# Performance work log

Hardware: AMD Instinct MI355X
Metric: run time of the kernel (lower is better)

The kernel has to match this reference:

```python
"""Two layers of a bidirectional hybrid encoder trunk with Hymba-style parallel head groups.

Each layer: RMSNorm -> ONE combined input projection whose columns are partitioned among
three token mixers (multi-scale centred pooling, bidirectional order-2 Hyena long
convolution, chunked gMLP spatial gating) -> outputs concatenated over head groups ->
ONE output projection -> residual add; then RMSNorm -> gated MLP with a centred depthwise
conv (width 3) between up-projection and activation -> residual add. Final RMSNorm.

Input  x: (BATCH, SEQ, D_MODEL) float32
Output  : (BATCH, SEQ, D_MODEL)
"""
import math
import jax, jax.numpy as jnp
from jax import lax
import numpy as np

D_MODEL = 2048
BATCH = 2
SEQ = 4096
DEPTH = 2

D_MIX = D_MODEL
D_POOL = D_MIX // 4
D_HYENA = 3 * D_MIX // 8
D_GMLP = D_MIX - D_POOL - D_HYENA
POOL_WINDOWS = (2, 4, 8, 16)
N_POOL_GROUPS = len(POOL_WINDOWS)
POOL_GROUP_DIM = D_POOL // N_POOL_GROUPS
FILTER_BANDS = 16
FILTER_EMB = 1 + 2 * FILTER_BANDS
FILTER_HIDDEN = 64
DECAY_TARGET = 1e-2
FAST_DECAY_PCT = 0.3
SLOW_DECAY_PCT = 1.5
CHUNK = 128
GMLP_HEAD_DIM = 128
N_GMLP_HEADS = D_GMLP // GMLP_HEAD_DIM
D_IN_PROJ = D_POOL + 3 * D_HYENA + 2 * D_GMLP
D_FF = 5632
CONV_WIDTH = 3
RMS_EPS = 1e-6
LN_EPS = 1e-5


def rmsnorm(x, g):
    xf = x.astype(jnp.float32)
    y = xf * lax.rsqrt(jnp.mean(xf * xf, axis=-1, keepdims=True) + RMS_EPS)
    return (y * g.astype(jnp.float32)).astype(x.dtype)


def layernorm(x, g, b):
    xf = x.astype(jnp.float32)
    mu = jnp.mean(xf, axis=-1, keepdims=True)
    var = jnp.mean(jnp.square(xf - mu), axis=-1, keepdims=True)
    y = (xf - mu) * lax.rsqrt(var + LN_EPS)
    return (y * g.astype(jnp.float32) + b.astype(jnp.float32)).astype(x.dtype)


def dwconv3(x, w, b):
    """Centred depthwise conv over positions, width 3, zero padding. x (B,L,C), w (3,C), b (C)."""
    L = x.shape[1]
    xp = jnp.pad(x, ((0, 0), (1, 1), (0, 0)))
    return xp[:, :L] * w[0] + xp[:, 1:L + 1] * w[1] + xp[:, 2:] * w[2] + b


def multiscale_pool_mixer(xa, w_pool, b_pool, scale):
    """Mixer A. xa (B,L,D_POOL): 4 channel groups, centred mean over windows 2/4/8/16
    (cumulative-sum form, count excludes padding) minus token, per-group linear, per-channel scale."""
    B, L, _ = xa.shape
    xf = xa.reshape(B, L, N_POOL_GROUPS, POOL_GROUP_DIM).astype(jnp.float32)
    csum = jnp.concatenate([jnp.zeros_like(xf[:, :1]), jnp.cumsum(xf, axis=1)], axis=1)
    t = np.arange(L)
    pooled = []
    for g, w in enumerate(POOL_WINDOWS):
        lo = np.maximum(t - w // 2, 0)
        hi = np.minimum(t + w // 2 - 1, L - 1)
        cnt = (hi - lo + 1).astype(np.float32)
        s = csum[:, hi + 1, g] - csum[:, lo, g]
        pooled.append(s / cnt[None, :, None])
    pooled = jnp.stack(pooled, axis=2)
    diff = (pooled - xf).astype(xa.dtype)
    y = jnp.einsum('blgc,gcd->blgd', diff, w_pool) + b_pool
    return y.reshape(B, L, D_POOL) * scale


def filter_features(L):
    """Positions 0..L-1 -> (L, FILTER_EMB) features [t, cos, -sin] and t in [0,1] (L,1)."""
    t = jnp.linspace(0.0, 1.0, L, dtype=jnp.float32)[:, None]
    w = 2.0 * math.pi * jnp.arange(L, dtype=jnp.float32)[:, None] / L
    f = jnp.linspace(1e-4, FILTER_BANDS - 1, FILTER_BANDS, dtype=jnp.float32)[None, :]
    return jnp.concatenate([t, jnp.cos(f * w), -jnp.sin(f * w)], axis=-1), t


def implicit_filters(feat, t, w1, b1, fr1, w2, b2, fr2, w3):
    """Small sine-activated FFN over positional features times exponential-decay window.
    Returns forward-lag and backward-lag filters, each (L, D_HYENA), float32."""
    f32 = lambda a: a.astype(jnp.float32)
    h = jnp.sin(f32(fr1) * (feat @ f32(w1) + f32(b1)))
    h = jnp.sin(f32(fr2) * (h @ f32(w2) + f32(b2)))
    h = h @ f32(w3)
    deltas = jnp.linspace(math.log(DECAY_TARGET) / SLOW_DECAY_PCT,
                          math.log(DECAY_TARGET) / FAST_DECAY_PCT, D_HYENA, dtype=jnp.float32)
    decay = jnp.exp(-t * jnp.abs(deltas)[None, :])
    return h[:, :D_HYENA] * decay, h[:, D_HYENA:] * decay


def bidirectional_fftconv(z, h_fwd, h_bwd):
    """y[t] = sum_{s<=t} h_fwd[t-s] z[s] + sum_{s>t} h_bwd[s-t] z[s], via FFT of size 2L."""
    B, L, C = z.shape
    k = jnp.concatenate([h_fwd, jnp.zeros((1, C), h_fwd.dtype), h_bwd[:0:-1]], axis=0)
    k_f = jnp.fft.rfft(k, n=2 * L, axis=0)
    z_f = jnp.fft.rfft(z.astype(jnp.float32), n=2 * L, axis=1)
    return jnp.fft.irfft(z_f * k_f[None], n=2 * L, axis=1)[:, :L]


def hyena_mixer(xb, short_w, short_b, h_fwd, h_bwd, d_skip):
    """Mixer B (order 2): x0 * (h * (x1 * v) + D * (x1 * v)) with width-3 convolved projections."""
    xs = dwconv3(xb, short_w, short_b)
    x0, x1, v = jnp.split(xs, 3, axis=-1)
    z = x1 * v
    y = bidirectional_fftconv(z, h_fwd, h_bwd).astype(z.dtype) + d_skip * z
    return x0 * y


def chunked_spatial_gating(xc, ln_g, ln_b, w_s, b_s):
    """Mixer C: gelu -> split u,v -> LayerNorm(v) -> per-head 128x128 position mixing within
    chunks of 128 positions (full, bidirectional) plus bias -> u * gate."""
    B, L, _ = xc.shape
    z = jax.nn.gelu(xc)
    u, v = jnp.split(z, 2, axis=-1)
    v = layernorm(v, ln_g, ln_b).reshape(B, L // CHUNK, CHUNK, N_GMLP_HEADS, GMLP_HEAD_DIM)
    g = jnp.einsum('bnpec,eqp->bnqec', v, w_s) + b_s.T[:, :, None]
    return u * g.reshape(B, L, D_GMLP)


def setup_inputs(seed: int = 0) -> dict:
    key = jax.random.key(seed)
    ks = jax.random.split(key, 27)
    nrm = lambda k, shape, s: s * jax.random.normal(k, shape, jnp.float32)
    c = POOL_GROUP_DIM
    return {
        "x": nrm(ks[0], (BATCH, SEQ, D_MODEL), 1.0),
        "norm_mix": 1.0 + nrm(ks[1], (DEPTH, D_MODEL), 0.05),
        "w_in": nrm(ks[2], (DEPTH, D_MODEL, D_IN_PROJ), D_MODEL ** -0.5),
        "pool_w": nrm(ks[3], (DEPTH, N_POOL_GROUPS, c, c), c ** -0.5),
        "pool_b": nrm(ks[4], (DEPTH, N_POOL_GROUPS, c), 0.02),
        "pool_scale": 1.0 + nrm(ks[5], (DEPTH, D_POOL), 0.1),
        "hy_short_w": nrm(ks[6], (DEPTH, CONV_WIDTH, 3 * D_HYENA), 0.5),
        "hy_short_b": nrm(ks[7], (DEPTH, 3 * D_HYENA), 0.02),
        "hy_filt_w1": nrm(ks[8], (DEPTH, FILTER_EMB, FILTER_HIDDEN), FILTER_EMB ** -0.5),
        "hy_filt_b1": nrm(ks[9], (DEPTH, FILTER_HIDDEN), 0.5),
        "hy_filt_freq1": 1.0 + nrm(ks[10], (DEPTH, FILTER_HIDDEN), 0.1),
        "hy_filt_w2": nrm(ks[11], (DEPTH, FILTER_HIDDEN, FILTER_HIDDEN), FILTER_HIDDEN ** -0.5),
        "hy_filt_b2": nrm(ks[12], (DEPTH, FILTER_HIDDEN), 0.5),
        "hy_filt_freq2": 1.0 + nrm(ks[13], (DEPTH, FILTER_HIDDEN), 0.1),
        "hy_filt_w3": nrm(ks[14], (DEPTH, FILTER_HIDDEN, 2 * D_HYENA), 0.005),
        "hy_skip": nrm(ks[15], (DEPTH, D_HYENA), 0.5),
        "gm_ln_g": 1.0 + nrm(ks[16], (DEPTH, D_GMLP), 0.05),
        "gm_ln_b": nrm(ks[17], (DEPTH, D_GMLP), 0.02),
        "gm_w_s": nrm(ks[18], (DEPTH, N_GMLP_HEADS, CHUNK, CHUNK), CHUNK ** -0.5),
        "gm_b_s": 1.0 + nrm(ks[19], (DEPTH, N_GMLP_HEADS, CHUNK), 0.1),
        "w_out": nrm(ks[20], (DEPTH, D_MIX, D_MODEL), D_MIX ** -0.5),
        "norm_ffn": 1.0 + nrm(ks[21], (DEPTH, D_MODEL), 0.05),
        "ffn_w_up": nrm(ks[22], (DEPTH, D_MODEL, 2 * D_FF), D_MODEL ** -0.5),
        "ffn_conv_w": nrm(ks[23], (DEPTH, CONV_WIDTH, 2 * D_FF), 0.5),
        "ffn_conv_b": nrm(ks[24], (DEPTH, 2 * D_FF), 0.02),
        "ffn_w_down": nrm(ks[25], (DEPTH, D_FF, D_MODEL), D_FF ** -0.5),
        "norm_final": 1.0 + nrm(ks[26], (D_MODEL,), 0.05),
    }


def reference(x, norm_mix, w_in, pool_w, pool_b, pool_scale, hy_short_w, hy_short_b,
              hy_filt_w1, hy_filt_b1, hy_filt_freq1, hy_filt_w2, hy_filt_b2, hy_filt_freq2,
              hy_filt_w3, hy_skip, gm_ln_g, gm_ln_b, gm_w_s, gm_b_s, w_out, norm_ffn,
              ffn_w_up, ffn_conv_w, ffn_conv_b, ffn_w_down, norm_final):
    L = x.shape[1]
    feat, t = filter_features(L)
    a_end = D_POOL
    b_end = D_POOL + 3 * D_HYENA
    for i in range(DEPTH):
        h = rmsnorm(x, norm_mix[i])
        p = h @ w_in[i]
        y_a = multiscale_pool_mixer(p[..., :a_end], pool_w[i], pool_b[i], pool_scale[i])
        h_fwd, h_bwd = implicit_filters(feat, t, hy_filt_w1[i], hy_filt_b1[i], hy_filt_freq1[i],
                                        hy_filt_w2[i], hy_filt_b2[i], hy_filt_freq2[i], hy_filt_w3[i])
        y_b = hyena_mixer(p[..., a_end:b_end], hy_short_w[i], hy_short_b[i], h_fwd, h_bwd, hy_skip[i])
        y_c = chunked_spatial_gating(p[..., b_end:], gm_ln_g[i], gm_ln_b[i], gm_w_s[i], gm_b_s[i])
        x = x + jnp.concatenate([y_a, y_b, y_c], axis=-1) @ w_out[i]
        h = rmsnorm(x, norm_ffn[i])
        up = dwconv3(h @ ffn_w_up[i], ffn_conv_w[i], ffn_conv_b[i])
        gate, val = jnp.split(up, 2, axis=-1)
        x = x + (jax.nn.silu(gate) * val) @ ffn_w_down[i]
    return rmsnorm(x, norm_final)
```

## Files before the change

kernel.hip:

```cpp
#include <hip/hip_runtime.h>
#include <hip/hip_cooperative_groups.h>
#include <cstdio>
namespace cg = cooperative_groups;

#define LAS __attribute__((address_space(3)))
typedef unsigned short bf16_t;
typedef short bf16x8 __attribute__((ext_vector_type(8)));
typedef float f32x4 __attribute__((ext_vector_type(4)));
typedef unsigned u32x4 __attribute__((ext_vector_type(4)));
typedef unsigned u32x2 __attribute__((ext_vector_type(2)));

constexpr int D_MODEL = 2048, SEQ = 4096, NTOK = 8192, D_INP = 4352, D_FF = 5632, D_UP = 11264;
constexpr int D_HY = 768, D_GM = 768;
constexpr int COL_HY = 512, COL_GM = 2816;
constexpr int MIX_HY = 512, MIX_GM = 1280;

constexpr size_t SZ_WT_IN = (size_t)D_INP * D_MODEL * 2, SZ_WT_OUT = (size_t)D_MODEL * D_MODEL * 2, SZ_WT_UP = (size_t)D_UP * D_MODEL * 2, SZ_WT_DN = (size_t)D_MODEL * D_FF * 2;
constexpr size_t SZ_POOLWT = 4 * 128 * 128 * 2, SZ_KF = (size_t)768 * 8192 * 8, SZ_H2 = (size_t)4096 * 64 * 4, SZ_STATS = (size_t)NTOK * 2 * 4;
constexpr size_t OFF_WT_IN = 0;
constexpr size_t OFF_WT_OUT = OFF_WT_IN + 2 * SZ_WT_IN;
constexpr size_t OFF_WT_UP = OFF_WT_OUT + 2 * SZ_WT_OUT;
constexpr size_t OFF_WT_DN = OFF_WT_UP + 2 * SZ_WT_UP;
constexpr size_t OFF_POOLWT = OFF_WT_DN + 2 * SZ_WT_DN;
constexpr size_t OFF_KF = OFF_POOLWT + 2 * SZ_POOLWT;
constexpr size_t OFF_H2 = OFF_KF + 2 * SZ_KF;
constexpr size_t OFF_STATS = OFF_H2 + 2 * SZ_H2;
constexpr size_t OFF_XA = OFF_STATS + 2 * SZ_STATS;
constexpr size_t OFF_H = OFF_XA + (size_t)NTOK * D_MODEL * 4;
constexpr size_t OFF_R1 = OFF_H + (size_t)(NTOK + 512) * D_MODEL * 2;
constexpr size_t OFF_P = OFF_R1;
constexpr size_t OFF_MIX = OFF_P + (size_t)NTOK * D_INP * 2;
constexpr size_t OFF_ZT = OFF_MIX + (size_t)NTOK * D_MODEL * 2;
constexpr size_t OFF_X0T = OFF_ZT + (size_t)768 * 8192 * 4;
constexpr size_t OFF_UP = OFF_R1;
constexpr size_t OFF_ACT = OFF_R1 + (size_t)NTOK * D_UP * 2;
constexpr size_t OFF_BAR = OFF_ACT + (size_t)NTOK * D_FF * 2;
constexpr size_t WS_END = OFF_BAR + 16384;
static_assert(OFF_X0T + (size_t)768 * 8192 * 4 <= OFF_ACT, "alias region");

constexpr int LDS_BYTES = 139264;
#ifndef PROBE
#define PROBE 0
#endif
#define REP(k) for (int rep_ = 0; rep_ < ((PROBE == (k)) ? 2 : 1); ++rep_)

struct Params {
    const float* in[27];
    float* out;
    unsigned char* ws;
    int ph_lo, ph_hi;
};
// ... 111 lines not shown
struct EpiBf16 {
    static constexpr bool PERM = true, CONV = false; static constexpr int GAPA = 0;
    bf16_t* O; int ldc;
    __device__ __forceinline__ void operator()(const f32x4 (&acc)[2][2][4][2], const Unit& u, int wr, int wc, int fr, int fq) const {
        const int row0 = u.pm * BM + wr * 64 + fr; const int col0 = u.pn * BM + wc * 32 + 8 * fq;
#pragma unroll
        for (int ai = 0; ai < 2; ++ai)
#pragma unroll
            for (int m = 0; m < 4; ++m) { bf16_t* rowp = O + (size_t)(row0 + ai * HALF + m * 16) * ldc + col0;
#pragma unroll
                for (int bj = 0; bj < 2; ++bj) { const f32x4 v0 = acc[ai][bj][m][0], v1 = acc[ai][bj][m][1];
                    u32x4 w; w.x = cvt_pk_bf16(v0[0], v0[1]); w.y = cvt_pk_bf16(v0[2], v0[3]); w.z = cvt_pk_bf16(v1[0], v1[1]); w.w = cvt_pk_bf16(v1[2], v1[3]);
                    *(u32x4*)(rowp + bj * HALF) = w; } }
    }
};
struct EpiBf16Gm {
    static constexpr bool PERM = true, CONV = false; static constexpr int GAPA = D_MODEL * 2;
    bf16_t* O; int ldc; float* stats;
    __device__ __forceinline__ void operator()(const f32x4 (&acc)[2][2][4][2], const Unit& u, int wr, int wc, int fr, int fq) const {
        const int row0 = u.pm * BM + wr * 64 + fr; const int col0 = u.pn * BM + wc * 32 + 8 * fq;
        const bool act = u.pn >= 11, st = u.pn >= 14;
#pragma unroll
        for (int ai = 0; ai < 2; ++ai)
#pragma unroll
            for (int m = 0; m < 4; ++m) { const int row = row0 + ai * HALF + m * 16; bf16_t* rowp = O + (size_t)row * ldc + col0; float s1 = 0.f, s2 = 0.f;
#pragma unroll
                for (int bj = 0; bj < 2; ++bj) { f32x4 v0 = acc[ai][bj][m][0], v1 = acc[ai][bj][m][1];
                    if (act) {
#pragma unroll
                        for (int j = 0; j < 4; ++j) { v0[j] = gelu_tanh(v0[j]); v1[j] = gelu_tanh(v1[j]); s1 += v0[j] + v1[j]; s2 += v0[j] * v0[j] + v1[j] * v1[j]; } }
                    u32x4 w; w.x = cvt_pk_bf16(v0[0], v0[1]); w.y = cvt_pk_bf16(v0[2], v0[3]); w.z = cvt_pk_bf16(v1[0], v1[1]); w.w = cvt_pk_bf16(v1[2], v1[3]);
                    *(u32x4*)(rowp + bj * HALF) = w; }
                if (st) { s1 += __shfl_xor(s1, 16, 64); s2 += __shfl_xor(s2, 16, 64); s1 += __shfl_xor(s1, 32, 64); s2 += __shfl_xor(s2, 32, 64);
                    if (fq == 0) { atomicAdd(stats + 2 * row, s1); atomicAdd(stats + 2 * row + 1, s2); } } }
    }
};
__device__ __forceinline__ float dpp_ror1(float v) { return __builtin_bit_cast(float, __builtin_amdgcn_mov_dpp(__builtin_bit_cast(int, v), 0x121, 0xf, 0xf, true)); }
__device__ __forceinline__ float dpp_rol1(float v) { return __builtin_bit_cast(float, __builtin_amdgcn_mov_dpp(__builtin_bit_cast(int, v), 0x12F, 0xf, 0xf, true)); }
struct EpiConvAct {
    static constexpr bool PERM = true, CONV = true; static constexpr int GAPA = 0;
    bf16_t* ACT; const float* cw; const float* cb;
    __device__ __forceinline__ void operator()(const f32x4 (&acc)[2][2][4][2], const Unit& u, int wr, int wc, int fr, int fq) const {
        const bool f0 = fr == 0, f15 = fr == 15;
#pragma unroll
        for (int n = 0; n < 2; ++n) {
            const int cg = 128 * u.pn + 32 * wc + 8 * fq + 4 * n;
            f32x4 wg[3], wv[3];
#pragma unroll
            for (int k = 0; k < 3; ++k) { wg[k] = *(const f32x4*)(cw + k * D_UP + cg); wv[k] = *(const f32x4*)(cw + k * D_UP + D_FF + cg); }
            const f32x4 bg = *(const f32x4*)(cb + cg), bv = *(const f32x4*)(cb + D_FF + cg);
#pragma unroll
            for (int ai = 0; ai < 2; ++ai) { const int pbase = 248 * u.pm + 62 * (2 * ai + wr);
                float rpg[4], rpv[4], lcg[4], lcv[4];
#pragma unroll
                for (int j = 0; j < 4; ++j) { rpg[j] = 0.f; rpv[j] = 0.f; lcg[j] = dpp_rol1(acc[ai][0][0][n][j]); lcv[j] = dpp_rol1(acc[ai][1][0][n][j]); }
#pragma unroll
                for (int m = 0; m < 4; ++m) { const int q = 16 * m + fr, pr = pbase + q; const int G = pr - 1 - (pr > 4097 ? 1 : 0);
                    const f32x4 gc = acc[ai][0][m][n], vc = acc[ai][1][m][n]; float o[4];
#pragma unroll
                    for (int j = 0; j < 4; ++j) {
                        const float rg = dpp_ror1(gc[j]), rv = dpp_ror1(vc[j]);
                        const float gp = (m > 0 && f0) ? rpg[j] : rg, vp = (m > 0 && f0) ? rpv[j] : rv;
                        float gn = lcg[j], vn = lcv[j];
                        if (m < 3) { const float a = dpp_rol1(acc[ai][0][m + 1][n][j]), b = dpp_rol1(acc[ai][1][m + 1][n][j]); gn = f15 ? a : gn; vn = f15 ? b : vn; lcg[j] = a; lcv[j] = b; }
                        rpg[j] = rg; rpv[j] = rv;
                        const float ga = __builtin_fmaf(wg[0][j], gp, __builtin_fmaf(wg[1][j], gc[j], __builtin_fmaf(wg[2][j], gn, bg[j])));
                        float va = __builtin_fmaf(wv[2][j], vn, bv[j]); asm volatile("" : "+v"(va));
                        va = __builtin_fmaf(wv[1][j], vc[j], va); asm volatile("" : "+v"(va));
                        va = __builtin_fmaf(wv[0][j], vp, va);
                        o[j] = silu(ga) * va; }
                    if (q >= 1 && q <= 62 && pr >= 1 && pr != 4097 && pr <= 8193) { u32x2 ow; ow.x = cvt_pk_bf16(o[0], o[1]); ow.y = cvt_pk_bf16(o[2], o[3]); *(u32x2*)(ACT + (size_t)G * D_FF + cg) = ow; } } }
        }
    }
};
struct EpiRes {
    static constexpr bool PERM = false, CONV = false; static constexpr int GAPA = 0;
    float* C; const float* R; int ldc;
    __device__ __forceinline__ void operator()(const f32x4 (&acc)[2][2][4][2], const Unit& u, int wr, int wc, int fr, int fq) const {
        const int row0 = u.pm * BM + wr * 64 + fr, col0 = u.pn * BM + wc * 32 + 4 * fq;
#pragma unroll
        for (int ai = 0; ai < 2; ++ai)
#pragma unroll
            for (int m = 0; m < 4; ++m) { const size_t ro = (size_t)(row0 + ai * HALF + m * 16) * ldc + col0;
#pragma unroll
                for (int bj = 0; bj < 2; ++bj)
#pragma unroll
                    for (int n = 0; n < 2; ++n) { const f32x4 r = *(const f32x4*)(R + ro + bj * HALF + n * 16); *(f32x4*)(C + ro + bj * HALF + n * 16) = acc[ai][bj][m][n] + r; } }
    }
};

template <class Epi, class Sched, int KDIM>
__device__ __forceinline__ void gemm_phase(LAS unsigned char* lds, const Gemm g, const Sched& S, const Epi& E) {
    int tid_ = threadIdx.x; asm volatile("" : "+v"(tid_));
    const int tid = tid_, wid = __builtin_amdgcn_readfirstlane(tid >> 6), lane = tid & 63, wr = wid >> 2, wc = wid & 3, fr = lane & 15, fq = lane >> 4;
    constexpr int K = KDIM, nt = K / BK;
    unsigned voffA[2], voffB[2];
#pragma unroll
    for (int i = 0; i < 2; ++i) { int R, C; stage_rc(tid * 16 + i * 8192, R, C); const int Rb = Epi::PERM ? ((R & ~31) + perm32(R & 31)) : R;
        const int Ra = Epi::CONV ? (62 * (R >> 6) + (R & 63)) : R;
        voffA[i] = (unsigned)(Ra * K + C) * 2u; voffB[i] = (unsigned)(Rb * K + C) * 2u; }
    const size_t kstep = (size_t)(BK * 2);
    const size_t hstep = (size_t)HALF * K * 2;
    const size_t tstep = 2 * hstep;
    const size_t hstepA = Epi::CONV ? (size_t)124 * K * 2 : hstep, tstepA = 2 * hstepA;
    const unsigned ldsw = (unsigned)wid * 1024u;
    const int aoff = lds_byte(wr * 64 + fr, fq * 8), boff = lds_byte(wc * 32 + fr, fq * 8);
#define PG8_SA(b, h) (((b) * 2 + (h)) * HTB)
#define PG8_SB(b, h) ((4 + (b) * 2 + (h)) * HTB)
#define PG8_STAGE(bufoff, gbase, voff) do { _Pragma("unroll") for (int _i = 0; _i < 2; ++_i) \
        __builtin_amdgcn_global_load_lds((const unsigned*)((const char*)(gbase) + (voff)[_i]), (LAS unsigned*)(lds + (bufoff) + ldsw + _i * 8192), 16, 0, 0); } while (0)
#define PG8_LDA(dst, b, h) do { _Pragma("unroll") for (int m = 0; m < 4; ++m) _Pragma("unroll") for (int k = 0; k < 2; ++k) dst[m][k] = *(const LAS bf16x8*)(lds + PG8_SA(b, h) + aoff + m * 2048 + k * 1024); } while (0)
#define PG8_LDB(dst, b, h) do { _Pragma("unroll") for (int n = 0; n < 2; ++n) _Pragma("unroll") for (int k = 0; k < 2; ++k) dst[n][k] = *(const LAS bf16x8*)(lds + PG8_SB(b, h) + boff + n * 2048 + k * 1024); } while (0)
#define PG8_MMA(ai, bj, At, Bt) do { __builtin_amdgcn_s_setprio(1); _Pragma("unroll") for (int m = 0; m < 4; ++m) _Pragma("unroll") for (int n = 0; n < 2; ++n) _Pragma("unroll") for (int k = 0; k < 2; ++k) \
        acc[ai][bj][m][n] = __builtin_amdgcn_mfma_f32_16x16x32_bf16(Bt[n][k], At[m][k], acc[ai][bj][m][n], 0, 0, 0); __builtin_amdgcn_s_setprio(0); } while (0)
#define PG8_WAIT_V(n) asm volatile("s_waitcnt vmcnt(" #n ")" ::: "memory")
#define PG8_WAIT_L(n) asm volatile("s_waitcnt lgkmcnt(" #n ")" ::: "memory")
#define PG8_BAR __builtin_amdgcn_s_barrier()
#define PG8_SCHED __builtin_amdgcn_sched_barrier(0)
    Unit cur, nxt; int ui = 0;
    if (!S.next(0, cur)) return;
// ... 244 lines not shown
    const int blk = tid >> 5, r = tid & 31; float2 x[16]; float2* b = B + blk * 528 + r;
#pragma unroll
    for (int k = 0; k < 16; ++k) x[k] = b[33 * k];
    radix16<INV>(x, rfr);
#pragma unroll
    for (int k = 0; k < 16; ++k) b[33 * k] = x[k];
}

__device__ void kf_item(const Params& p, int item, unsigned char* smem) {
    const int l = item / 384, cp = item % 384, c0 = 2 * cp;
    const int tid = tid_l();
    float2* B0 = (float2*)smem; float2* B1 = B0 + FFT_BUF;
    const float* KT = (const float*)(p.ws + OFF_ACT) + ((size_t)l * 768 + c0) * 8192 + tid;
    float2 x0[16], x1[16];
#pragma unroll
    for (int k = 0; k < 16; ++k) { x0[k] = make_float2(KT[512 * k], 0.f); x1[k] = make_float2(KT[8192 + 512 * k], 0.f); }
    const float rf = (float)tid * (1.0f / 8192.0f);
    radix16<false>(x0, rf); radix16<false>(x1, rf);
#pragma unroll
    for (int k = 0; k < 16; ++k) { B0[phys(tid + 512 * k)] = x0[k]; B1[phys(tid + 512 * k)] = x1[k]; }
    __syncthreads();
    { const float r2 = launder_f((float)(tid & 31) * (1.0f / 512.0f)); fft_pass2<false>(B0, tid, r2); fft_pass2<false>(B1, tid, r2); }
    __syncthreads();
    { const int blk = tid & 255, ch = tid >> 8; float2* B = ch ? B1 : B0; float2 y[32];
#pragma unroll
      for (int k = 0; k < 32; ++k) y[k] = B[blk * 33 + k];
      radix32<false>(y);
      float2* KF = (float2*)(p.ws + OFF_KF) + ((size_t)l * 768 + c0 + ch) * 8192 + blk * 2; const float sc = 1.0f / 8192.0f;
#pragma unroll
      for (int k = 0; k < 32; k += 2) *(float4*)(KF + (k >> 1) * 512) = make_float4(y[k].x * sc, y[k].y * sc, y[k + 1].x * sc, y[k + 1].y * sc); }
    __syncthreads();
}

__device__ void norm_phase(const float* __restrict__ x, const float* __restrict__ g, bf16_t* hb, float* hf) {
    const int tid = tid_l(); const int lane = tid & 63; const int gw = blockIdx.x * 8 + (tid >> 6), nw = gridDim.x * 8;
    for (int row = gw; row < NTOK; row += nw) {
        const float* xr = x + (size_t)row * D_MODEL;
        float4 v[8]; float ss = 0.f;
#pragma unroll
        for (int i = 0; i < 8; ++i) { v[i] = *(const float4*)(xr + i * 256 + lane * 4); ss += v[i].x * v[i].x + v[i].y * v[i].y + v[i].z * v[i].z + v[i].w * v[i].w; }
        ss = wave_sum(ss);
        const float rs = rsqrtf(ss * (1.0f / D_MODEL) + 1e-6f);
#pragma unroll
        for (int i = 0; i < 8; ++i) { const float4 gg = *(const float4*)(g + i * 256 + lane * 4);
            const float y0 = v[i].x * rs * gg.x, y1 = v[i].y * rs * gg.y, y2 = v[i].z * rs * gg.z, y3 = v[i].w * rs * gg.w;
            if (hb) { u32x2 w; w.x = cvt_pk_bf16(y0, y1); w.y = cvt_pk_bf16(y2, y3); *(u32x2*)(hb + (size_t)(row + 1 + (row >> 12)) * D_MODEL + i * 256 + lane * 4) = w; }
            else { *(float4*)(hf + (size_t)row * D_MODEL + i * 256 + lane * 4) = make_float4(y0, y1, y2, y3); } }
    }
}

__device__ void pool_item(const Params& p, int l, int item, unsigned char* smem) {
    const int tt = item >> 2, g = item & 3;
    const int tid = tid_l(), lane = tid & 63, w = tid >> 6, fr = lane & 15, fq = lane >> 4;
    const bf16_t* P = (const bf16_t*)(p.ws + OFF_P); bf16_t* MIX = (bf16_t*)(p.ws + OFF_MIX);
    const int row0 = tt * 128, b0 = (row0 / SEQ) * SEQ;
    float* X = (float*)smem;
    bf16_t* A = (bf16_t*)(smem + 144 * 129 * 4);
    for (int idx = tid; idx < 144 * 16; idx += 512) { const int r = idx >> 4, c8 = (idx & 15) * 8; const int row = row0 - 8 + r;
        u32x4 v = (u32x4){0u, 0u, 0u, 0u};
        if (row >= b0 && row < b0 + SEQ) v = *(const u32x4*)(P + (size_t)row * D_INP + g * 128 + c8);
        float* xp = X + r * 129 + c8;
        xp[0] = lo_bf(v.x); xp[1] = hi_bf(v.x); xp[2] = lo_bf(v.y); xp[3] = hi_bf(v.y); xp[4] = lo_bf(v.z); xp[5] = hi_bf(v.z); xp[6] = lo_bf(v.w); xp[7] = hi_bf(v.w); }
    __syncthreads();
    { const int c = tid & 127, tq = tid >> 7; const int hw = 1 << g;
      const float* xc = X + (tq * 32 + 8) * 129 + c;
      float s = 0.f;
      for (int q = -hw; q < hw; ++q) s += xc[q * 129];
      const int tb = row0 + tq * 32 - b0;
#pragma unroll 8
      for (int i = 0; i < 32; ++i) { const int t = tb + i; const int lo = max(t - hw, 0), hi = min(t + hw - 1, SEQ - 1);
          const float d = s * __builtin_amdgcn_rcpf((float)(hi - lo + 1)) - xc[i * 129];
          A[(tq * 32 + i) * 136 + c] = (bf16_t)(cvt_pk_bf16(d, 0.f) & 0xffffu);
          s += xc[(i + hw) * 129] - xc[(i - hw) * 129]; } }
// ... 31 lines not shown
      for (int s3 = 0; s3 < 3; ++s3) {
#pragma unroll
          for (int k = 0; k < 3; ++k) { const float2 v = *(const float2*)(sw + k * 2304 + s3 * 768 + ch); w[s3][k][0] = v.x; w[s3][k][1] = v.y; }
          const float2 v = *(const float2*)(sb + s3 * 768 + ch); bb[s3][0] = v.x; bb[s3][1] = v.y; }
      const int r0 = row0 + tr * 8; const bf16_t* pr = P + (size_t)r0 * D_INP + COL_HY + ch;
      unsigned pm[3], pc[3], pn[3];
#pragma unroll
      for (int s3 = 0; s3 < 3; ++s3) { pm[s3] = ((r0 & (SEQ - 1)) != 0) ? *(const unsigned*)(pr - D_INP + s3 * 768) : 0u; pc[s3] = *(const unsigned*)(pr + s3 * 768); }
#pragma unroll
      for (int i = 0; i < 8; ++i) { const int row = r0 + i;
#pragma unroll
          for (int s3 = 0; s3 < 3; ++s3) pn[s3] = ((row & (SEQ - 1)) != SEQ - 1) ? *(const unsigned*)(pr + (size_t)(i + 1) * D_INP + s3 * 768) : 0u;
          float o[3][2];
#pragma unroll
          for (int s3 = 0; s3 < 3; ++s3) { o[s3][0] = w[s3][0][0] * lo_bf(pm[s3]) + w[s3][1][0] * lo_bf(pc[s3]) + w[s3][2][0] * lo_bf(pn[s3]) + bb[s3][0];
                                           o[s3][1] = w[s3][0][1] * hi_bf(pm[s3]) + w[s3][1][1] * hi_bf(pc[s3]) + w[s3][2][1] * hi_bf(pn[s3]) + bb[s3][1]; }
          const int tl = tr * 8 + i;
          zt[(2 * cpq) * 65 + tl] = o[1][0] * o[2][0]; zt[(2 * cpq + 1) * 65 + tl] = o[1][1] * o[2][1];
          xt[(2 * cpq) * 65 + tl] = o[0][0]; xt[(2 * cpq + 1) * 65 + tl] = o[0][1];
#pragma unroll
          for (int s3 = 0; s3 < 3; ++s3) { pm[s3] = pc[s3]; pc[s3] = pn[s3]; } } }
    __syncthreads();
    { const int tl = tid & 63, cr = tid >> 6; const int row = row0 + tl, b = row >> 12, t = row & (SEQ - 1);
#pragma unroll
      for (int i = 0; i < 16; ++i) { const int c = cr * 16 + i; const size_t o = (size_t)(ct * 128 + c) * 8192 + b * 4096 + t; ZT[o] = zt[c * 65 + tl]; X0T[o] = xt[c * 65 + tl]; } }
    __syncthreads();
}

constexpr int GM_NH = 3;
__device__ void gmlp_item(const Params& p, int l, int item, unsigned char* smem) {
    const int n = item / (6 / GM_NH), e0 = (item % (6 / GM_NH)) * GM_NH;
    const int tid = tid_l(), lane = tid & 63, w = tid >> 6, fr = lane & 15, fq = lane >> 4;
    const bf16_t* P = (const bf16_t*)(p.ws + OFF_P); bf16_t* MIX = (bf16_t*)(p.ws + OFF_MIX);
    const float* stats = (const float*)(p.ws + OFF_STATS) + (size_t)l * NTOK * 2;
    const float* lng = inp(16) + l * 768; const float* lnb = inp(17) + l * 768;
    bf16_t* VT = (bf16_t*)smem;
    const int t0 = n * 128;
    const int q = 16 * w + fr; const size_t qrow = (size_t)(t0 + q);
    float g0[GM_NH], g1[GM_NH], be0[GM_NH], be1[GM_NH], bq[GM_NH]; u32x2 uu[GM_NH][8]; bf16x8 wf[GM_NH][4];
#pragma unroll
    for (int h = 0; h < GM_NH; ++h) { const int e = e0 + h;
        g0[h] = lng[e * 128 + lane]; g1[h] = lng[e * 128 + 64 + lane]; be0[h] = lnb[e * 128 + lane]; be1[h] = lnb[e * 128 + 64 + lane];
        bq[h] = (inp(19) + (l * 6 + e) * 128)[q];
#pragma unroll
        for (int cb = 0; cb < 8; ++cb) uu[h][cb] = *(const u32x2*)(P + qrow * D_INP + COL_GM + e * 128 + cb * 16 + 4 * fq);
        const float* ws_ = inp(18) + (size_t)(l * 6 + e) * 128 * 128;
#pragma unroll
        for (int ks = 0; ks < 4; ++ks) { const float* wp = ws_ + (16 * w + fr) * 128 + ks * 32 + fq * 8; const float4 a = *(const float4*)wp, b = *(const float4*)(wp + 4);
            u32x4 t; t.x = cvt_pk_bf16(a.x, a.y); t.y = cvt_pk_bf16(a.z, a.w); t.z = cvt_pk_bf16(b.x, b.y); t.w = cvt_pk_bf16(b.z, b.w); wf[h][ks] = __builtin_bit_cast(bf16x8, t); } }
#pragma unroll
    for (int i = 0; i < 16; ++i) { const int pl = 16 * w + i; const size_t row = (size_t)(t0 + pl); const bf16_t* pr = P + row * D_INP + COL_GM + 768 + e0 * 128;
        const float2 st = *(const float2*)(stats + 2 * row);
        const float mean = st.x * (1.0f / 768.0f); const float rstd = rsqrtf(fmaxf(st.y * (1.0f / 768.0f) - mean * mean, 0.f) + 1e-5f);
#pragma unroll
        for (int h = 0; h < GM_NH; ++h) {
            const float y0 = (bf2f(pr[h * 128 + lane]) - mean) * rstd * g0[h] + be0[h], y1 = (bf2f(pr[h * 128 + 64 + lane]) - mean) * rstd * g1[h] + be1[h];
            const unsigned pk = cvt_pk_bf16(y0, y1);
            VT[(h * 128 + lane) * 132 + pl] = (bf16_t)(pk & 0xffffu); VT[(h * 128 + 64 + lane) * 132 + pl] = (bf16_t)(pk >> 16); } }
    __syncthreads();
#pragma unroll
    for (int h = 0; h < GM_NH; ++h) { const int e = e0 + h;
        f32x4 acc[8];
#pragma unroll
        for (int cb = 0; cb < 8; ++cb) acc[cb] = (f32x4){0.f, 0.f, 0.f, 0.f};
#pragma unroll
        for (int ks = 0; ks < 4; ++ks)
#pragma unroll
            for (int cb = 0; cb < 8; ++cb) { const bf16_t* vp = VT + (h * 128 + cb * 16 + fr) * 132 + ks * 32 + fq * 8; const u32x2 lo = *(const u32x2*)vp, hi = *(const u32x2*)(vp + 4);
                u32x4 t; t.x = lo.x; t.y = lo.y; t.z = hi.x; t.w = hi.y;
                acc[cb] = __builtin_amdgcn_mfma_f32_16x16x32_bf16(__builtin_bit_cast(bf16x8, t), wf[h][ks], acc[cb], 0, 0, 0); }
#pragma unroll
        for (int cb = 0; cb < 8; ++cb) { const int c = cb * 16 + 4 * fq;
            const float u0 = lo_bf(uu[h][cb].x), u1 = hi_bf(uu[h][cb].x), u2 = lo_bf(uu[h][cb].y), u3 = hi_bf(uu[h][cb].y);
            u32x2 o; o.x = cvt_pk_bf16(u0 * (acc[cb][0] + bq[h]), u1 * (acc[cb][1] + bq[h])); o.y = cvt_pk_bf16(u2 * (acc[cb][2] + bq[h]), u3 * (acc[cb][3] + bq[h]));
            *(u32x2*)(MIX + qrow * D_MODEL + MIX_GM + e * 128 + c) = o; } }
    __syncthreads();
}

__device__ void fft_item(const Params& p, int l, int cp, unsigned char* smem) {
    const int tid = tid_l(); const int c0 = 2 * cp;
    float2* B0 = (float2*)smem;
    const float* ZT = (const float*)(p.ws + OFF_ZT) + (size_t)c0 * 8192; const float* X0T = (const float*)(p.ws + OFF_X0T) + (size_t)c0 * 8192;
    const float rf = (float)tid * (1.0f / 8192.0f);
#pragma unroll
    for (int ch = 0; ch < 2; ++ch) { float2 x[16]; float2* B = B0 + ch * FFT_BUF; const float* z = ZT + ch * 8192 + tid;
// ... 68 lines not shown
        gc = *(const u32x4*)(UP + (size_t)r0 * D_UP + colg); vc = *(const u32x4*)(UP + (size_t)r0 * D_UP + colv);
        for (int r = r0; r < r0 + 16; ++r) {
            if ((r & (SEQ - 1)) != SEQ - 1) { gn = *(const u32x4*)(UP + (size_t)(r + 1) * D_UP + colg); vn = *(const u32x4*)(UP + (size_t)(r + 1) * D_UP + colv); }
            else { gn = (u32x4){0u, 0u, 0u, 0u}; vn = gn; }
            float o[8];
#pragma unroll
            for (int q = 0; q < 4; ++q) {
                const float ga = wg[0][2 * q] * lo_bf(gm[q]) + wg[1][2 * q] * lo_bf(gc[q]) + wg[2][2 * q] * lo_bf(gn[q]) + bg[2 * q];
                const float gb = wg[0][2 * q + 1] * hi_bf(gm[q]) + wg[1][2 * q + 1] * hi_bf(gc[q]) + wg[2][2 * q + 1] * hi_bf(gn[q]) + bg[2 * q + 1];
                const float va = wv[0][2 * q] * lo_bf(vm[q]) + wv[1][2 * q] * lo_bf(vc[q]) + wv[2][2 * q] * lo_bf(vn[q]) + bv[2 * q];
                const float vb = wv[0][2 * q + 1] * hi_bf(vm[q]) + wv[1][2 * q + 1] * hi_bf(vc[q]) + wv[2][2 * q + 1] * hi_bf(vn[q]) + bv[2 * q + 1];
                o[2 * q] = silu(ga) * va; o[2 * q + 1] = silu(gb) * vb; }
            u32x4 ow; ow.x = cvt_pk_bf16(o[0], o[1]); ow.y = cvt_pk_bf16(o[2], o[3]); ow.z = cvt_pk_bf16(o[4], o[5]); ow.w = cvt_pk_bf16(o[6], o[7]);
            *(u32x4*)(ACT + (size_t)r * D_FF + ncol) = ow;
            gm = gc; vm = vc; gc = gn; vc = vn;
        }
    }
}

__global__ void __launch_bounds__(512, 2) fwd_megakernel(Params p) {
    extern __shared__ __attribute__((aligned(16))) unsigned char smem[];
    cg::grid_group grid = cg::this_grid();
    const int G = gridDim.x, bid = blockIdx.x;
    int step = 0;
    if (p.ph_hi < 0) grid.sync();
    volatile LAS unsigned* xst = (volatile LAS unsigned*)(LAS unsigned char*)(smem + LDS_BYTES - 16);
    if (threadIdx.x < 4) xst[threadIdx.x] = 0u;
    __syncthreads();
    XcdBarrier xb = xcd_barrier_post((unsigned*)(p.ws + OFF_BAR), xst);
#define STEP_BEGIN if (step >= p.ph_lo && step < p.ph_hi) {
#define STEP_END } ++step; if (step > p.ph_lo && step < p.ph_hi) xcd_barrier(xb);

    bf16_t* H = (bf16_t*)(p.ws + OFF_H);
    float* XA = (float*)(p.ws + OFF_XA);
#if PROBE == 6
    for (int i = 0; i < 20; ++i) xcd_barrier(xb);
#endif

    STEP_BEGIN
        for (int it = bid; it < NI_FILT; it += G) filter_item(p, it, (float*)smem);
        convert_range(p, 0, 0, 0, R_DN + 2 * NI_POOL, bid, G, (float*)smem);
        { float* st = (float*)(p.ws + OFF_STATS); for (int i = bid * 512 + tid_l(); i < 2 * NTOK * 2; i += G * 512) st[i] = 0.f; }
        if (bid < 3) { const int zr = bid == 0 ? 0 : (bid == 1 ? 4097 : 8194); for (int i = tid_l(); i < D_MODEL / 2; i += 512) ((unsigned*)(H + (size_t)zr * D_MODEL))[i] = 0u; }
        norm_phase(inp(0), inp(1), H, nullptr);
    STEP_END

    for (int l = 0; l < 2; ++l) {
        STEP_BEGIN
            pg8::Gemm g{H + D_MODEL, (const bf16_t*)(p.ws + OFF_WT_IN + l * SZ_WT_IN), NTOK, D_INP, D_MODEL}; pg8::StaticOrder S; S.init(NTOK, D_INP, G, bid);
            pg8::EpiBf16Gm E{(bf16_t*)(p.ws + OFF_P), D_INP, (float*)(p.ws + OFF_STATS) + (size_t)l * NTOK * 2};
            pg8::gemm_phase<pg8::EpiBf16Gm, pg8::StaticOrder, D_MODEL>((LAS unsigned char*)smem, g, S, E);
            { const int rem = (NTOK / 256) * (D_INP / 256) % G;
              if (bid >= rem) for (int rep_ = 0; rep_ < (PROBE == 11 ? 2 : 1); ++rep_) {
                  if (l == 0) { for (int it = bid - rem; it < 768; it += G - rem) kf_item(p, it, smem); convert_range(p, 1, 1, 0, NI_IN, bid - rem, G - rem, (float*)smem); convert_range(p, 1, 0, R_DN + NT3, NI_DN - NT3, bid - rem, G - rem, (float*)smem); }
                  else { convert_range(p, 1, 1, R_OUT, NI_OUT + NI_UP, bid - rem, G - rem, (float*)smem); convert_range(p, 1, 1, R_DN + NT3, NI_DN - NT3, bid - rem, G - rem, (float*)smem); } } }
        STEP_END
        STEP_BEGIN
            for (int it = bid; it < 768; it += G) hypre_item(p, l, it, smem);
        STEP_END
        STEP_BEGIN
            for (int rep_ = 0; rep_ < (PROBE == 13 ? 2 : 1); ++rep_) {
            for (int it = bid; it < 256; it += G) fft_item(p, l, (it & 7) * 48 + (it >> 3), smem);
            unsigned* wq = (unsigned*)(p.ws + OFF_BAR) + 3500 + l + 8 * rep_;
            for (;;) {
                __syncthreads();
                if (threadIdx.x == 0) xst[2] = atomicAdd(wq, 1u);
                __syncthreads();
                const int it = __builtin_amdgcn_readfirstlane((int)xst[2]);
                if (it >= 128 + 128 + 256) break;
                if (it < 128) fft_item(p, l, (it & 7) * 48 + 32 + (it >> 3), smem); else if (it < 256) gmlp_item(p, l, it - 128, smem); else pool_item(p, l, it - 256, smem);
            }
            }
#if PROBE == 21
            for (int it = bid; it < 256; it += G) pool_item(p, l, it, smem);
#elif PROBE == 22
            for (int it = bid; it < 128; it += G) gmlp_item(p, l, it, smem);
#elif PROBE == 3
            for (int it = bid; it < 384; it += G) fft_item(p, l, it, smem);
#endif
        STEP_END
        STEP_BEGIN
            pg8::Gemm g{(const bf16_t*)(p.ws + OFF_MIX), (const bf16_t*)(p.ws + OFF_WT_OUT + l * SZ_WT_OUT), NTOK, D_MODEL, D_MODEL}; pg8::StaticOrder S; S.init(NTOK, D_MODEL, G, bid);
            pg8::EpiRes E{XA, l == 0 ? inp(0) : XA, D_MODEL};
            pg8::gemm_phase<pg8::EpiRes, pg8::StaticOrder, D_MODEL>((LAS unsigned char*)smem, g, S, E);
        STEP_END
        STEP_BEGIN
            REP(5) norm_phase(XA, inp(21) + l * D_MODEL, H, nullptr);
        STEP_END
        STEP_BEGIN
            pg8::Gemm g{H, (const bf16_t*)(p.ws + OFF_WT_UP + l * SZ_WT_UP), NTOK, D_UP, D_MODEL}; pg8::StaticOrder S; S.init_tiles(34, D_UP / 256, G, bid);
            pg8::EpiConvAct E{(bf16_t*)(p.ws + OFF_ACT), inp(23) + (size_t)l * 3 * D_UP, inp(24) + (size_t)l * D_UP};
            pg8::gemm_phase<pg8::EpiConvAct, pg8::StaticOrder, D_MODEL>((LAS unsigned char*)smem, g, S, E);
#if PROBE == 7
            pg8::gemm_phase<pg8::EpiConvAct, pg8::StaticOrder, D_MODEL>((LAS unsigned char*)smem, g, S, E);
#endif
            { const int rem = (34 * (D_UP / 256)) % G; if (bid >= rem) convert_range(p, 1, l, R_DN, NT3, bid - rem, G - rem, (float*)smem); }
        STEP_END
        STEP_BEGIN
            pg8::Gemm g{(const bf16_t*)(p.ws + OFF_ACT), (const bf16_t*)(p.ws + OFF_WT_DN + l * SZ_WT_DN), NTOK, D_MODEL, D_FF}; pg8::StaticOrder S; S.init(NTOK, D_MODEL, G, bid);
            pg8::EpiRes E{XA, XA, D_MODEL};
            pg8::gemm_phase<pg8::EpiRes, pg8::StaticOrder, D_FF>((LAS unsigned char*)smem, g, S, E);
        STEP_END
        STEP_BEGIN
            if (l == 0) norm_phase(XA, inp(1) + D_MODEL, H, nullptr); else norm_phase(XA, inp(26), nullptr, p.out);
        STEP_END
    }
}

constexpr int N_STEPS = 17;
#ifndef MULTI_LAUNCH
#define MULTI_LAUNCH 0
#endif

extern "C" void kernel_launch(void* const* d_in, const int* in_sizes, int n_in, void* d_out, int out_size, void* d_ws, size_t ws_size, hipStream_t stream) {
    static int grid = 0;
    if (grid == 0) {
        if (n_in != 27 || ws_size < WS_END) { fprintf(stderr, "kernel_launch: need 27 inputs and %zu bytes of workspace (got %d, %zu)\n", (size_t)WS_END, n_in, ws_size); grid = -1; return; }
        int dev = 0, cus = 0, per_cu = 0;
        hipGetDevice(&dev); hipDeviceGetAttribute(&cus, hipDeviceAttributeMultiprocessorCount, dev);
        if (hipFuncSetAttribute((const void*)fwd_megakernel, hipFuncAttributeMaxDynamicSharedMemorySize, LDS_BYTES) != hipSuccess) { fprintf(stderr, "kernel_launch: hipFuncSetAttribute failed\n"); grid = -1; return; }
        if (hipOccupancyMaxActiveBlocksPerMultiprocessor(&per_cu, (const void*)fwd_megakernel, 512, LDS_BYTES) != hipSuccess || per_cu < 1) { fprintf(stderr, "kernel_launch: occupancy query gave %d\n", per_cu); per_cu = 1; }
        (void)hipGetLastError();
        grid = cus * 1;
    }
    if (grid < 0) return;
    if (hipMemsetAsync((char*)d_ws + OFF_BAR, 0, 16384, stream) != hipSuccess) { fprintf(stderr, "kernel_launch: memset failed\n"); return; }
    Params p{};
    for (int i = 0; i < 27; ++i) p.in[i] = (const float*)d_in[i];
    p.out = (float*)d_out; p.ws = (unsigned char*)d_ws;
#if MULTI_LAUNCH
    for (int s = 0; s < N_STEPS; ++s) { p.ph_lo = s; p.ph_hi = s + 1; hipLaunchKernelGGL(fwd_megakernel, dim3(grid), dim3(512), LDS_BYTES, stream, p); }
#else
    p.ph_lo = 0; p.ph_hi = N_STEPS;
    void* args[] = {&p};
    hipError_t e = hipLaunchCooperativeKernel((const void*)fwd_megakernel, dim3(grid), dim3(512), args, LDS_BYTES, stream);
    if (e != hipSuccess) fprintf(stderr, "cooperative launch failed: %s (grid %d)\n", hipGetErrorString(e), grid);
#endif
// ... 2 lines not shown
```

Measured before the change: 2.049 ms.

## Store residual stream in bf16, replace stats atomics with slots, unify mixer queue

The residual stream XA changes from fp32 to bf16. The residual GEMM epilogues and the norm phases read and write bf16, which halves residual traffic. The gMLP LayerNorm statistics are now written to per-tile, per-wave slots and summed by the reader, replacing the float atomics and the zeroing pass. The static FFT pre-pass is folded into the dynamic work queue, and the REP(5) probe repetition around the FFN norm is removed. Keeping the residual in bf16 adds rounding error that builds up across layers.

```diff
diff --git a/kernel.hip b/kernel.hip
--- a/kernel.hip
+++ b/kernel.hip
@@ -16,7 +16,7 @@
 constexpr int MIX_HY = 512, MIX_GM = 1280;
 
 constexpr size_t SZ_WT_IN = (size_t)D_INP * D_MODEL * 2, SZ_WT_OUT = (size_t)D_MODEL * D_MODEL * 2, SZ_WT_UP = (size_t)D_UP * D_MODEL * 2, SZ_WT_DN = (size_t)D_MODEL * D_FF * 2;
-constexpr size_t SZ_POOLWT = 4 * 128 * 128 * 2, SZ_KF = (size_t)768 * 8192 * 8, SZ_H2 = (size_t)4096 * 64 * 4, SZ_STATS = (size_t)NTOK * 2 * 4;
+constexpr size_t SZ_POOLWT = 4 * 128 * 128 * 2, SZ_KF = (size_t)768 * 8192 * 8, SZ_H2 = (size_t)4096 * 64 * 4, SZ_STATS = (size_t)NTOK * 12 * 2 * 4;
 constexpr size_t OFF_WT_IN = 0;
 constexpr size_t OFF_WT_OUT = OFF_WT_IN + 2 * SZ_WT_IN;
 constexpr size_t OFF_WT_UP = OFF_WT_OUT + 2 * SZ_WT_OUT;
@@ -194,7 +194,7 @@
                     u32x4 w; w.x = cvt_pk_bf16(v0[0], v0[1]); w.y = cvt_pk_bf16(v0[2], v0[3]); w.z = cvt_pk_bf16(v1[0], v1[1]); w.w = cvt_pk_bf16(v1[2], v1[3]);
                     *(u32x4*)(rowp + bj * HALF) = w; }
                 if (st) { s1 += __shfl_xor(s1, 16, 64); s2 += __shfl_xor(s2, 16, 64); s1 += __shfl_xor(s1, 32, 64); s2 += __shfl_xor(s2, 32, 64);
-                    if (fq == 0) { atomicAdd(stats + 2 * row, s1); atomicAdd(stats + 2 * row + 1, s2); } } }
+                    if (fq == 0) *(float2*)(stats + ((size_t)row * 12 + (u.pn - 14) * 4 + wc) * 2) = make_float2(s1, s2); } }
     }
 };
 __device__ __forceinline__ float dpp_ror1(float v) { return __builtin_bit_cast(float, __builtin_amdgcn_mov_dpp(__builtin_bit_cast(int, v), 0x121, 0xf, 0xf, true)); }
@@ -235,19 +235,23 @@
         }
     }
 };
-struct EpiRes {
-    static constexpr bool PERM = false, CONV = false; static constexpr int GAPA = 0;
-    float* C; const float* R; int ldc;
+template <bool RF32> struct EpiRes {
+    static constexpr bool PERM = true, CONV = false; static constexpr int GAPA = 0;
+    bf16_t* C; const void* R; int ldc;
     __device__ __forceinline__ void operator()(const f32x4 (&acc)[2][2][4][2], const Unit& u, int wr, int wc, int fr, int fq) const {
-        const int row0 = u.pm * BM + wr * 64 + fr, col0 = u.pn * BM + wc * 32 + 4 * fq;
+        const int row0 = u.pm * BM + wr * 64 + fr, col0 = u.pn * BM + wc * 32 + 8 * fq;
 #pragma unroll
         for (int ai = 0; ai < 2; ++ai)
 #pragma unroll
             for (int m = 0; m < 4; ++m) { const size_t ro = (size_t)(row0 + ai * HALF + m * 16) * ldc + col0;
 #pragma unroll
-                for (int bj = 0; bj < 2; ++bj)
-#pragma unroll
-                    for (int n = 0; n < 2; ++n) { const f32x4 r = *(const f32x4*)(R + ro + bj * HALF + n * 16); *(f32x4*)(C + ro + bj * HALF + n * 16) = acc[ai][bj][m][n] + r; } }
+                for (int bj = 0; bj < 2; ++bj) { f32x4 r0, r1;
+                    if (RF32) { const float* rp = (const float*)R + ro + bj * HALF; r0 = *(const f32x4*)rp; r1 = *(const f32x4*)(rp + 4); }
+                    else { const u32x4 rr = *(const u32x4*)((const bf16_t*)R + ro + bj * HALF);
+                        r0 = (f32x4){lo_bf(rr.x), hi_bf(rr.x), lo_bf(rr.y), hi_bf(rr.y)}; r1 = (f32x4){lo_bf(rr.z), hi_bf(rr.z), lo_bf(rr.w), hi_bf(rr.w)}; }
+                    const f32x4 o0 = acc[ai][bj][m][0] + r0, o1 = acc[ai][bj][m][1] + r1;
+                    u32x4 w; w.x = cvt_pk_bf16(o0[0], o0[1]); w.y = cvt_pk_bf16(o0[2], o0[3]); w.z = cvt_pk_bf16(o1[0], o1[1]); w.w = cvt_pk_bf16(o1[2], o1[3]);
+                    *(u32x4*)(C + ro + bj * HALF) = w; } }
     }
 };
 
@@ -558,13 +562,15 @@
     __syncthreads();
 }
 
-__device__ void norm_phase(const float* __restrict__ x, const float* __restrict__ g, bf16_t* hb, float* hf) {
+template <bool XF32> __device__ void norm_phase(const void* __restrict__ xin, const float* __restrict__ g, bf16_t* hb, float* hf) {
     const int tid = tid_l(); const int lane = tid & 63; const int gw = blockIdx.x * 8 + (tid >> 6), nw = gridDim.x * 8;
     for (int row = gw; row < NTOK; row += nw) {
-        const float* xr = x + (size_t)row * D_MODEL;
         float4 v[8]; float ss = 0.f;
 #pragma unroll
-        for (int i = 0; i < 8; ++i) { v[i] = *(const float4*)(xr + i * 256 + lane * 4); ss += v[i].x * v[i].x + v[i].y * v[i].y + v[i].z * v[i].z + v[i].w * v[i].w; }
+        for (int i = 0; i < 8; ++i) {
+            if (XF32) v[i] = *(const float4*)((const float*)xin + (size_t)row * D_MODEL + i * 256 + lane * 4);
+            else { const u32x2 u = *(const u32x2*)((const bf16_t*)xin + (size_t)row * D_MODEL + i * 256 + lane * 4); v[i] = make_float4(lo_bf(u.x), hi_bf(u.x), lo_bf(u.y), hi_bf(u.y)); }
+            ss += v[i].x * v[i].x + v[i].y * v[i].y + v[i].z * v[i].z + v[i].w * v[i].w; }
         ss = wave_sum(ss);
         const float rs = rsqrtf(ss * (1.0f / D_MODEL) + 1e-6f);
 #pragma unroll
@@ -662,7 +668,7 @@
     const int n = item / (6 / GM_NH), e0 = (item % (6 / GM_NH)) * GM_NH;
     const int tid = tid_l(), lane = tid & 63, w = tid >> 6, fr = lane & 15, fq = lane >> 4;
     const bf16_t* P = (const bf16_t*)(p.ws + OFF_P); bf16_t* MIX = (bf16_t*)(p.ws + OFF_MIX);
-    const float* stats = (const float*)(p.ws + OFF_STATS) + (size_t)l * NTOK * 2;
+    const float* stats = (const float*)(p.ws + OFF_STATS) + (size_t)l * NTOK * 24;
     const float* lng = inp(16) + l * 768; const float* lnb = inp(17) + l * 768;
     bf16_t* VT = (bf16_t*)smem;
     const int t0 = n * 128;
@@ -680,7 +686,10 @@
             u32x4 t; t.x = cvt_pk_bf16(a.x, a.y); t.y = cvt_pk_bf16(a.z, a.w); t.z = cvt_pk_bf16(b.x, b.y); t.w = cvt_pk_bf16(b.z, b.w); wf[h][ks] = __builtin_bit_cast(bf16x8, t); } }
 #pragma unroll
     for (int i = 0; i < 16; ++i) { const int pl = 16 * w + i; const size_t row = (size_t)(t0 + pl); const bf16_t* pr = P + row * D_INP + COL_GM + 768 + e0 * 128;
-        const float2 st = *(const float2*)(stats + 2 * row);
+        float2 st; { const f32x4* sp = (const f32x4*)(stats + row * 24); f32x4 a = sp[0];
+#pragma unroll
+          for (int k = 1; k < 6; ++k) a += sp[k];
+          st = make_float2(a[0] + a[2], a[1] + a[3]); }
         const float mean = st.x * (1.0f / 768.0f); const float rstd = rsqrtf(fmaxf(st.y * (1.0f / 768.0f) - mean * mean, 0.f) + 1e-5f);
 #pragma unroll
         for (int h = 0; h < GM_NH; ++h) {
@@ -815,7 +824,7 @@
 #define STEP_END } ++step; if (step > p.ph_lo && step < p.ph_hi) xcd_barrier(xb);
 
     bf16_t* H = (bf16_t*)(p.ws + OFF_H);
-    float* XA = (float*)(p.ws + OFF_XA);
+    bf16_t* XA = (bf16_t*)(p.ws + OFF_XA);
 #if PROBE == 6
     for (int i = 0; i < 20; ++i) xcd_barrier(xb);
 #endif
@@ -823,15 +832,14 @@
     STEP_BEGIN
         for (int it = bid; it < NI_FILT; it += G) filter_item(p, it, (float*)smem);
         convert_range(p, 0, 0, 0, R_DN + 2 * NI_POOL, bid, G, (float*)smem);
-        { float* st = (float*)(p.ws + OFF_STATS); for (int i = bid * 512 + tid_l(); i < 2 * NTOK * 2; i += G * 512) st[i] = 0.f; }
         if (bid < 3) { const int zr = bid == 0 ? 0 : (bid == 1 ? 4097 : 8194); for (int i = tid_l(); i < D_MODEL / 2; i += 512) ((unsigned*)(H + (size_t)zr * D_MODEL))[i] = 0u; }
-        norm_phase(inp(0), inp(1), H, nullptr);
+        norm_phase<true>(inp(0), inp(1), H, nullptr);
     STEP_END
 
     for (int l = 0; l < 2; ++l) {
         STEP_BEGIN
             pg8::Gemm g{H + D_MODEL, (const bf16_t*)(p.ws + OFF_WT_IN + l * SZ_WT_IN), NTOK, D_INP, D_MODEL}; pg8::StaticOrder S; S.init(NTOK, D_INP, G, bid);
-            pg8::EpiBf16Gm E{(bf16_t*)(p.ws + OFF_P), D_INP, (float*)(p.ws + OFF_STATS) + (size_t)l * NTOK * 2};
+            pg8::EpiBf16Gm E{(bf16_t*)(p.ws + OFF_P), D_INP, (float*)(p.ws + OFF_STATS) + (size_t)l * NTOK * 24};
             pg8::gemm_phase<pg8::EpiBf16Gm, pg8::StaticOrder, D_MODEL>((LAS unsigned char*)smem, g, S, E);
             { const int rem = (NTOK / 256) * (D_INP / 256) % G;
               if (bid >= rem) for (int rep_ = 0; rep_ < (PROBE == 11 ? 2 : 1); ++rep_) {
@@ -843,15 +851,14 @@
         STEP_END
         STEP_BEGIN
             for (int rep_ = 0; rep_ < (PROBE == 13 ? 2 : 1); ++rep_) {
-            for (int it = bid; it < 256; it += G) fft_item(p, l, (it & 7) * 48 + (it >> 3), smem);
             unsigned* wq = (unsigned*)(p.ws + OFF_BAR) + 3500 + l + 8 * rep_;
             for (;;) {
                 __syncthreads();
                 if (threadIdx.x == 0) xst[2] = atomicAdd(wq, 1u);
                 __syncthreads();
                 const int it = __builtin_amdgcn_readfirstlane((int)xst[2]);
-                if (it >= 128 + 128 + 256) break;
-                if (it < 128) fft_item(p, l, (it & 7) * 48 + 32 + (it >> 3), smem); else if (it < 256) gmlp_item(p, l, it - 128, smem); else pool_item(p, l, it - 256, smem);
+                if (it >= 384 + 128 + 256) break;
+                if (it < 384) fft_item(p, l, it, smem); else if (it < 512) gmlp_item(p, l, it - 384, smem); else pool_item(p, l, it - 512, smem);
             }
             }
 #if PROBE == 21
@@ -864,11 +871,11 @@
         STEP_END
         STEP_BEGIN
             pg8::Gemm g{(const bf16_t*)(p.ws + OFF_MIX), (const bf16_t*)(p.ws + OFF_WT_OUT + l * SZ_WT_OUT), NTOK, D_MODEL, D_MODEL}; pg8::StaticOrder S; S.init(NTOK, D_MODEL, G, bid);
-            pg8::EpiRes E{XA, l == 0 ? inp(0) : XA, D_MODEL};
-            pg8::gemm_phase<pg8::EpiRes, pg8::StaticOrder, D_MODEL>((LAS unsigned char*)smem, g, S, E);
+            if (l == 0) { pg8::EpiRes<true> E{XA, inp(0), D_MODEL}; pg8::gemm_phase<pg8::EpiRes<true>, pg8::StaticOrder, D_MODEL>((LAS unsigned char*)smem, g, S, E); }
+            else { pg8::EpiRes<false> E{XA, XA, D_MODEL}; pg8::gemm_phase<pg8::EpiRes<false>, pg8::StaticOrder, D_MODEL>((LAS unsigned char*)smem, g, S, E); }
         STEP_END
         STEP_BEGIN
-            REP(5) norm_phase(XA, inp(21) + l * D_MODEL, H, nullptr);
+            norm_phase<false>(XA, inp(21) + l * D_MODEL, H, nullptr);
         STEP_END
         STEP_BEGIN
             pg8::Gemm g{H, (const bf16_t*)(p.ws + OFF_WT_UP + l * SZ_WT_UP), NTOK, D_UP, D_MODEL}; pg8::StaticOrder S; S.init_tiles(34, D_UP / 256, G, bid);
@@ -881,11 +888,11 @@
         STEP_END
         STEP_BEGIN
             pg8::Gemm g{(const bf16_t*)(p.ws + OFF_ACT), (const bf16_t*)(p.ws + OFF_WT_DN + l * SZ_WT_DN), NTOK, D_MODEL, D_FF}; pg8::StaticOrder S; S.init(NTOK, D_MODEL, G, bid);
-            pg8::EpiRes E{XA, XA, D_MODEL};
-            pg8::gemm_phase<pg8::EpiRes, pg8::StaticOrder, D_FF>((LAS unsigned char*)smem, g, S, E);
+            pg8::EpiRes<false> E{XA, XA, D_MODEL};
+            pg8::gemm_phase<pg8::EpiRes<false>, pg8::StaticOrder, D_FF>((LAS unsigned char*)smem, g, S, E);
         STEP_END
         STEP_BEGIN
-            if (l == 0) norm_phase(XA, inp(1) + D_MODEL, H, nullptr); else norm_phase(XA, inp(26), nullptr, p.out);
+            if (l == 0) norm_phase<false>(XA, inp(1) + D_MODEL, H, nullptr); else norm_phase<false>(XA, inp(26), nullptr, p.out);
         STEP_END
     }
 }
```

Measured after the change: 2.002 ms. 1.02x faster.
